# Kernel tuning notes

Hardware: AMD Instinct MI355X
Metric: run time of the kernel (lower is better)

## Reference

```python
import jax, jax.numpy as jnp
from jax import lax
import numpy as np

D_MODEL = 2048
BATCH = 2
SEQ = 4096
DEPTH = 1
DEC_BATCH = 32
DEC_SEQ = 1
PAST_LEN = 16384
PAGE_SIZE = 128

ATT_HEADS = 8
ATT_KV_HEADS = 2
ATT_HEAD_DIM = 128
ATT_WIDTH = ATT_HEADS * ATT_HEAD_DIM
ATT_KV_WIDTH = ATT_KV_HEADS * ATT_HEAD_DIM
ATT_SCALE = ATT_HEAD_DIM ** -0.5
IDX_HEADS = 16
IDX_DIM = 64
IDX_SCALE = (IDX_HEADS * IDX_DIM) ** -0.5
TOPK_MAX = 256
Q_BLOCK = 128
ML_HEADS = 4
ML_QK_DIM = 128
ML_V_DIM = 256
ML_WIDTH = ML_HEADS * ML_V_DIM
ML_CHUNK = 64
MIX_WIDTH = ATT_WIDTH + ML_WIDTH
RMS_EPS = 1e-6
IN_SIZES = (ATT_WIDTH, ATT_KV_WIDTH, ATT_KV_WIDTH, IDX_HEADS * IDX_DIM, IDX_DIM, IDX_HEADS, ATT_WIDTH,
            ML_HEADS * ML_QK_DIM, ML_HEADS * ML_QK_DIM, ML_WIDTH, ML_HEADS, ML_HEADS, ML_WIDTH, ML_WIDTH)
IN_WIDTH = sum(IN_SIZES)


def rmsnorm(x, w):
    xf = x.astype(jnp.float32)
    y = xf * lax.rsqrt(jnp.mean(xf * xf, axis=-1, keepdims=True) + RMS_EPS) * w.astype(jnp.float32)
    return y.astype(x.dtype)


def project(h, w_in, b_i, b_f):
    B, T, _ = h.shape
    split_points = [int(s) for s in np.cumsum(IN_SIZES)[:-1]]
    (aq, ak, av, iq, ik, iw, az, mq, mk, mv, mi, mf, mo, mz) = jnp.split(h @ w_in, split_points, axis=-1)
    f32 = jnp.float32
    return dict(
        q=aq.reshape(B, T, ATT_HEADS, ATT_HEAD_DIM),
        k=ak.reshape(B, T, ATT_KV_HEADS, ATT_HEAD_DIM),
        v=av.reshape(B, T, ATT_KV_HEADS, ATT_HEAD_DIM),
        qi=iq.reshape(B, T, IDX_HEADS, IDX_DIM),
        ki=ik,
        wi=iw,
        az=az,
        mq=mq.reshape(B, T, ML_HEADS, ML_QK_DIM),
        mk=mk.reshape(B, T, ML_HEADS, ML_QK_DIM) * (ML_QK_DIM ** -0.5),
        mv=mv.reshape(B, T, ML_HEADS, ML_V_DIM),
        ig=mi.astype(f32) + b_i.astype(f32),
        lf=jax.nn.log_sigmoid(mf.astype(f32) + b_f.astype(f32)),
        mo=mo, mz=mz)


def indexer_scores(qi, ki, wi):
    s = jax.nn.relu(jnp.einsum('bqhd,bld->bqlh', qi.astype(jnp.float32), ki.astype(jnp.float32)))
    return jnp.einsum('bqlh,bqh->bql', s, wi.astype(jnp.float32)) * IDX_SCALE


def sparse_attend(q, kg, vg, valid):
    B, Q = q.shape[:2]
    G = ATT_HEADS // ATT_KV_HEADS
    qg = q.reshape(B, Q, ATT_KV_HEADS, G, ATT_HEAD_DIM).astype(jnp.float32)
    logits = jnp.einsum('bqhgd,bqjhd->bqhgj', qg, kg.astype(jnp.float32)) * ATT_SCALE
    logits = jnp.where(valid[:, :, None, None, :], logits, -jnp.inf)
    p = jax.nn.softmax(logits, axis=-1)
    o = jnp.einsum('bqhgj,bqjhd->bqhgd', p, vg.astype(jnp.float32))
    return o.reshape(B, Q, ATT_WIDTH)


def gather_rows(a, idx):
    return jax.vmap(lambda aa, ii: aa[ii])(a, idx)


def dsa_prompt(q, k, v, qi, ki, wi):
    B, S = q.shape[:2]
    topk = min(TOPK_MAX, S // 4)
    nb = S // Q_BLOCK
    key_pos = jnp.arange(S)

    def block(args):
        i, qb, qib, wib = args
        pos = i * Q_BLOCK + jnp.arange(Q_BLOCK)
        scores = indexer_scores(qib, ki, wib)
        scores = jnp.where((key_pos[None, :] <= pos[:, None])[None], scores, -jnp.inf)
        _, idx = lax.top_k(scores, topk)
        valid = idx <= pos[None, :, None]
        return sparse_attend(qb, gather_rows(k, idx), gather_rows(v, idx), valid)

    qb = q.reshape(B, nb, Q_BLOCK, ATT_HEADS, ATT_HEAD_DIM).swapaxes(0, 1)
    qib = qi.reshape(B, nb, Q_BLOCK, IDX_HEADS, IDX_DIM).swapaxes(0, 1)
    wib = wi.reshape(B, nb, Q_BLOCK, IDX_HEADS).swapaxes(0, 1)
    out = lax.map(block, (jnp.arange(nb), qb, qib, wib))
    return out.swapaxes(0, 1).reshape(B, S, ATT_WIDTH)


def dsa_sample(q, k_new, v_new, qi, ki_new, wi, cache_k, cache_v, cache_ik, page_table):
    Bd, T = q.shape[:2]
    past = page_table.shape[1] * PAGE_SIZE
    L = past + T
    topk = min(TOPK_MAX, L // 4)
    ki_past = cache_ik[page_table].reshape(Bd, past, IDX_DIM)
    ki_all = jnp.concatenate([ki_past, ki_new.astype(ki_past.dtype)], axis=1)
    scores = indexer_scores(qi, ki_all, wi)
    pos = past + jnp.arange(T)
    scores = jnp.where((jnp.arange(L)[None, :] <= pos[:, None])[None], scores, -jnp.inf)
    _, idx = lax.top_k(scores, topk)
    valid = idx <= pos[None, :, None]
    in_past = idx < past
    ip = jnp.minimum(idx, past - 1)
    phys = jax.vmap(lambda pt, ii: pt[ii])(page_table, ip // PAGE_SIZE)
    off = ip % PAGE_SIZE
    inew = jnp.clip(idx - past, 0, T - 1)
    kg = jnp.where(in_past[..., None, None], cache_k[phys, off], gather_rows(k_new.astype(cache_k.dtype), inew))
    vg = jnp.where(in_past[..., None, None], cache_v[phys, off], gather_rows(v_new.astype(cache_v.dtype), inew))
    return sparse_attend(q, kg, vg, valid)


def mlstm_chunk(carry, xs):
    C, n, m = carry
    q, k, v, ig, lf = xs
    L = q.shape[2]
    b = jnp.cumsum(lf, axis=-1)
    causal = jnp.tril(jnp.ones((L, L), dtype=bool))
    log_d = jnp.where(causal, b[..., :, None] - b[..., None, :] + ig[..., None, :], -jnp.inf)
    log_a = b + m[..., None]
    m_t = jnp.maximum(log_a, jnp.max(log_d, axis=-1))
    d = jnp.exp(log_d - m_t[..., None])
    a = jnp.exp(log_a - m_t)
    s = jnp.einsum('bhtd,bhsd->bhts', q, k) * d
    num = a[..., None] * jnp.einsum('bhvd,bhtd->bhtv', C, q) + jnp.einsum('bhts,bhsv->bhtv', s, v)
    den = a * jnp.einsum('bhd,bhtd->bht', n, q) + jnp.sum(s, axis=-1)
    h = num / jnp.maximum(jnp.abs(den), jnp.exp(-m_t))[..., None]
    m_new = m_t[..., -1]
    w = jnp.exp(b[..., -1:] - b + ig - m_new[..., None])
    a_end = a[..., -1]
    C_new = a_end[..., None, None] * C + jnp.einsum('bhs,bhsv,bhsd->bhvd', w, v, k)
    n_new = a_end[..., None] * n + jnp.einsum('bhs,bhsd->bhd', w, k)
    return (C_new, n_new, m_new), h


def mlstm_run(q, k, v, ig, lf, C0, n0, m0, chunk):
    B, T, H, _ = q.shape
    nc = T // chunk
    f32 = jnp.float32
    seq4 = lambda a: a.astype(f32).reshape(B, nc, chunk, H, a.shape[-1]).transpose(1, 0, 3, 2, 4)
    seq3 = lambda a: a.astype(f32).reshape(B, nc, chunk, H).transpose(1, 0, 3, 2)
    (C, n, m), h = lax.scan(mlstm_chunk, (C0.astype(f32), n0.astype(f32), m0.astype(f32)),
                            (seq4(q), seq4(k), seq4(v), seq3(ig), seq3(lf)))
    h = h.transpose(1, 0, 3, 2, 4).reshape(B, T, H, ML_V_DIM)
    return h, C, n, m


def merge(x, att_o, p, h_ml, ml_norm_w, w_out):
    B, T, _ = x.shape
    a = att_o.astype(x.dtype) * jax.nn.silu(p['az'])
    hn = h_ml * lax.rsqrt(jnp.mean(h_ml * h_ml, axis=-1, keepdims=True) + RMS_EPS)
    hn = hn * ml_norm_w.astype(jnp.float32).reshape(ML_HEADS, ML_V_DIM)
    mo = hn.reshape(B, T, ML_WIDTH).astype(x.dtype) * jax.nn.sigmoid(p['mo']) * jax.nn.silu(p['mz'])
    return x + jnp.concatenate([a, mo], axis=-1) @ w_out


def setup_inputs(seed: int = 0) -> dict:
    key = jax.random.key(seed)
    ks = jax.random.split(key, 20)
    n_pages = PAST_LEN // PAGE_SIZE
    used = DEC_BATCH * n_pages
    n_pool = used + max(1, used // 4)
    f32 = jnp.float32
    page_table = jax.random.permutation(ks[0], n_pool)[:used].reshape(DEC_BATCH, n_pages).astype(jnp.int32)
    return {
        'x_prompt': jax.random.normal(ks[1], (BATCH, SEQ, D_MODEL), f32),
        'x_sample': jax.random.normal(ks[2], (DEC_BATCH, DEC_SEQ, D_MODEL), f32),
        'cache_k': jax.random.normal(ks[3], (DEPTH, n_pool, PAGE_SIZE, ATT_KV_HEADS, ATT_HEAD_DIM), f32),
        'cache_v': jax.random.normal(ks[4], (DEPTH, n_pool, PAGE_SIZE, ATT_KV_HEADS, ATT_HEAD_DIM), f32),
        'cache_idx_k': jax.random.normal(ks[5], (DEPTH, n_pool, PAGE_SIZE, IDX_DIM), f32),
        'state_C': 0.1 * jax.random.normal(ks[6], (DEPTH, DEC_BATCH, ML_HEADS, ML_V_DIM, ML_QK_DIM), f32),
        'state_n': 0.5 * jax.random.normal(ks[7], (DEPTH, DEC_BATCH, ML_HEADS, ML_QK_DIM), f32),
        'state_m': jax.random.normal(ks[8], (DEPTH, DEC_BATCH, ML_HEADS), f32),
        'page_table': page_table,
        'norm_w': 1.0 + 0.01 * jax.random.normal(ks[9], (DEPTH, D_MODEL), f32),
        'w_in': jax.random.normal(ks[10], (DEPTH, D_MODEL, IN_WIDTH), f32) * D_MODEL ** -0.5,
        'b_igate': 0.1 * jax.random.normal(ks[11], (DEPTH, ML_HEADS), f32),
        'b_fgate': 3.0 + 0.1 * jax.random.normal(ks[12], (DEPTH, ML_HEADS), f32),
        'ml_norm_w': 1.0 + 0.01 * jax.random.normal(ks[13], (DEPTH, ML_WIDTH), f32),
        'w_out': jax.random.normal(ks[14], (DEPTH, MIX_WIDTH, D_MODEL), f32) * MIX_WIDTH ** -0.5,
        'final_norm_w': 1.0 + 0.01 * jax.random.normal(ks[15], (D_MODEL,), f32),
    }


def reference(x_prompt, x_sample, cache_k, cache_v, cache_idx_k, state_C, state_n, state_m, page_table,
              norm_w, w_in, b_igate, b_fgate, ml_norm_w, w_out, final_norm_w):
    xp, xs = x_prompt, x_sample
    Bp = xp.shape[0]
    kp_l, vp_l, ikp_l, Cp_l, np_l, mp_l = [], [], [], [], [], []
    ks_l, vs_l, iks_l, Cs_l, ns_l, ms_l = [], [], [], [], [], []
    for l in range(DEPTH):
        p = project(rmsnorm(xp, norm_w[l]), w_in[l], b_igate[l], b_fgate[l])
        att = dsa_prompt(p['q'], p['k'], p['v'], p['qi'], p['ki'], p['wi'])
        zC = jnp.zeros((Bp, ML_HEADS, ML_V_DIM, ML_QK_DIM), jnp.float32)
        zn = jnp.zeros((Bp, ML_HEADS, ML_QK_DIM), jnp.float32)
        zm = jnp.zeros((Bp, ML_HEADS), jnp.float32)
        h_ml, C1, n1, m1 = mlstm_run(p['mq'], p['mk'], p['mv'], p['ig'], p['lf'], zC, zn, zm, ML_CHUNK)
        xp = merge(xp, att, p, h_ml, ml_norm_w[l], w_out[l])
        kp_l.append(p['k']); vp_l.append(p['v']); ikp_l.append(p['ki'])
        Cp_l.append(C1); np_l.append(n1); mp_l.append(m1)
        s = project(rmsnorm(xs, norm_w[l]), w_in[l], b_igate[l], b_fgate[l])
        att_s = dsa_sample(s['q'], s['k'], s['v'], s['qi'], s['ki'], s['wi'],
                           cache_k[l], cache_v[l], cache_idx_k[l], page_table)
        h_s, C2, n2, m2 = mlstm_run(s['mq'], s['mk'], s['mv'], s['ig'], s['lf'],
                                    state_C[l], state_n[l], state_m[l], xs.shape[1])
        xs = merge(xs, att_s, s, h_s, ml_norm_w[l], w_out[l])
        ks_l.append(s['k']); vs_l.append(s['v']); iks_l.append(s['ki'])
        Cs_l.append(C2); ns_l.append(n2); ms_l.append(m2)
    y_prompt = rmsnorm(xp, final_norm_w)
    y_sample = rmsnorm(xs, final_norm_w)
    return (y_prompt, y_sample,
            jnp.stack(kp_l), jnp.stack(vp_l), jnp.stack(ikp_l), jnp.stack(Cp_l), jnp.stack(np_l), jnp.stack(mp_l),
            jnp.stack(ks_l), jnp.stack(vs_l), jnp.stack(iks_l), jnp.stack(Cs_l), jnp.stack(ns_l), jnp.stack(ms_l))
```

## Files before the change

kernel.hip:

```cpp
#include <hip/hip_runtime.h>
#include <cstdio>
#include <cstdint>
namespace pg8 {
#define PG8_LAS __attribute__((address_space(3)))
typedef unsigned short bf16_t;
typedef short bf16x8 __attribute__((ext_vector_type(8)));
typedef float f32x4 __attribute__((ext_vector_type(4)));
typedef unsigned u32x4 __attribute__((ext_vector_type(4)));
constexpr int BM = 256, BK = 64, HALF = 128, HTB = HALF * BK * 2  , STAGE_BYTES = 8 * HTB, NXCD = 8, WGM = 8;

__host__ __device__ __forceinline__ int lds_byte(int r, int c) { const int st = (r >> 4) * 2 + (c >> 5), rr = r & 15, cc = c & 31, ob = rr * 64 + cc * 2; return st * 1024 + (ob ^ (((ob >> 9) & 1) << 5)); }
__host__ __device__ __forceinline__ void stage_rc(int b, int& R, int& C) { const int st = b / 1024, sb = b % 1024, swz = sb ^ (((sb >> 9) & 1) << 5); R = (st >> 1) * 16 + swz / 64; C = (st & 1) * 32 + (swz % 64) / 2; }
__host__ __device__ __forceinline__ int perm32(int rho) { const int n = rho >> 4, i = rho & 15; return 8 * (i >> 2) + 4 * n + (i & 3); }

struct Unit { int pm, pn; };
struct Gemm { const bf16_t* A; const bf16_t* Bt; int M, N, K; };

struct StaticOrder {
    int nM, nN, nwg, G, c;
    __host__ __device__ void init(int M, int N, int G_, int c_) { nM = M / BM; nN = N / BM; nwg = nM * nN; G = G_; c = c_; }
    __host__ __device__ bool next(int i, Unit& u) const {
        const long L = (long)i * G + c; if (L >= nwg) return false;
        int wgid = (int)L; { const int q = nwg / NXCD, r = nwg % NXCD, xcd = wgid % NXCD, off = wgid / NXCD; wgid = (xcd < r ? xcd * (q + 1) : r * (q + 1) + (xcd - r) * q) + off; }
        const int nig = WGM * nN, gid = wgid / nig, fm = gid * WGM, gsz = (nM - fm) < WGM ? (nM - fm) : WGM;
// ... 389 lines not shown
#pragma unroll
        for (int j = 0; j < 4; ++j) o[64 * j] = (v4u){0u, 0u, 0u, 0u}; }
}

__device__ __forceinline__ float log_sigmoidf_(float x) { return fminf(x, 0.f) - log1pf(__expf(-fabsf(x))); }
struct EpiIn {
    static constexpr bool PERM = true, AFTER_DRAIN = false;
    bf16* P; float* out; float* WI; float* IG; float* LF; bf16* KIB; const float* b_i; const float* b_f; bf16* KVC;
    __device__ __forceinline__ void operator()(const pg8::f32x4 (&acc)[2][2][4][2], const pg8::Unit& u, int wr, int wc, int fr, int fq) const {
        const int row0 = u.pm * 256 + wr * 64 + fr, g8 = wc * 32 + 8 * fq, col0 = u.pn * 256 + g8;
        const float sc = (u.pn == PN_MK0 || u.pn == PN_MK1) ? MK_SCALE : 1.f;
#pragma unroll
        for (int ai = 0; ai < 2; ++ai)
#pragma unroll
            for (int m = 0; m < 4; ++m) {
                const int row = row0 + ai * 128 + m * 16;
                if (row < MROWS) {
                    bf16* rowp = P + (size_t)row * NPAD + col0;
#pragma unroll
                    for (int bj = 0; bj < 2; ++bj) { const f32x4 v0 = acc[ai][bj][m][0] * sc, v1 = acc[ai][bj][m][1] * sc;
                        v4u w; w.x = pg8::cvt_pk_bf16(v0[0], v0[1]); w.y = pg8::cvt_pk_bf16(v0[2], v0[3]); w.z = pg8::cvt_pk_bf16(v1[0], v1[1]); w.w = pg8::cvt_pk_bf16(v1[2], v1[3]);
                        *(v4u*)(rowp + bj * 128) = w; }
                    if (u.pn == PN_K || u.pn == PN_V) {
                        float* dst = (row < MP) ? out + (u.pn == PN_K ? O_KP : O_VP) + (size_t)row * 256 : out + (u.pn == PN_K ? O_KS : O_VS) + (size_t)(row - MP) * 256;
#pragma unroll
                        for (int bj = 0; bj < 2; ++bj) { *(f32x4*)(dst + g8 + bj * 128) = acc[ai][bj][m][0]; *(f32x4*)(dst + g8 + bj * 128 + 4) = acc[ai][bj][m][1]; }
                        if (row < MP) {
#pragma unroll
                            for (int bj = 0; bj < 2; ++bj) { const f32x4 v0 = acc[ai][bj][m][0], v1 = acc[ai][bj][m][1];
                                v4u w; w.x = pg8::cvt_pk_bf16(v0[0], v0[1]); w.y = pg8::cvt_pk_bf16(v0[2], v0[3]); w.z = pg8::cvt_pk_bf16(v1[0], v1[1]); w.w = pg8::cvt_pk_bf16(v1[2], v1[3]);
                                *(v4u*)(KVC + ((size_t)(((row >> 12) * 2 + bj) * SEQ + (row & 4095))) * 256 + (u.pn == PN_V ? 128 : 0) + g8) = w; }
                        }
                    }
                    if (u.pn == PN_MISC) {
                        const f32x4 v0 = acc[ai][0][m][0], v1 = acc[ai][0][m][1];
                        if (g8 < 64) {
                            float* dst = (row < MP) ? out + O_IKP + (size_t)row * 64 : out + O_IKS + (size_t)(row - MP) * 64;
                            *(f32x4*)(dst + g8) = v0; *(f32x4*)(dst + g8 + 4) = v1;
                            v4u w; w.x = pg8::cvt_pk_bf16(v0[0], v0[1]); w.y = pg8::cvt_pk_bf16(v0[2], v0[3]); w.z = pg8::cvt_pk_bf16(v1[0], v1[1]); w.w = pg8::cvt_pk_bf16(v1[2], v1[3]);
                            *(v4u*)(KIB + (size_t)row * 64 + g8) = w;
                        } else if (g8 < 80) {
                            *(f32x4*)(WI + (size_t)row * 16 + (g8 - 64)) = v0; *(f32x4*)(WI + (size_t)row * 16 + (g8 - 64) + 4) = v1;
                        } else if (g8 == 80) {
                            f32x4 ig, lf;
#pragma unroll
                            for (int j = 0; j < 4; ++j) { ig[j] = v0[j] + b_i[j]; lf[j] = log_sigmoidf_(v1[j] + b_f[j]); }
                            *(f32x4*)(IG + (size_t)row * 4) = ig; *(f32x4*)(LF + (size_t)row * 4) = lf;
                        }
                    }
                }
            }
    }
};
constexpr int P2_NS = 128, P2_WA = 3;
constexpr int IXPAD = 32;
constexpr int RPQ = 2192;
template <int MODE>
__device__ __forceinline__ void p2_indexer(Frame& F) {
    const int lane = F.lane, r = lane & 31, hh = lane >> 5;
    LAS float* wl = (LAS float*)(F.lds + 32 * RPQ);
    constexpr int TPB = 128 * 129 / 2, VPB = TPB + 128 * IXPAD, VTOT = 2 * VPB;
    const int ns = (F.G == 256) ? P2_NS : 0;
    auto cumw = [&](int i) -> long { return i < ns ? (long)i * P2_WA : (long)ns * P2_WA + (long)(i - ns) * 16; };
    const long totw = cumw(F.G);
    const int lo = (int)((long)VTOT * cumw(blockIdx.x) / totw), hi = (int)((long)VTOT * cumw(blockIdx.x + 1) / totw);
    int idx = lo;
    while (idx < hi) {
        const int b = idx / VPB, rr = idx % VPB;
        int qt = (int)((sqrtf((float)((2 * IXPAD + 1) * (2 * IXPAD + 1)) + 8.f * (float)rr) - (float)(2 * IXPAD + 1)) * 0.5f);
        while (qt * (qt + 1) / 2 + IXPAD * qt > rr) --qt;
        while ((qt + 1) * (qt + 2) / 2 + IXPAD * (qt + 1) <= rr) ++qt;
        const int off = rr - (qt * (qt + 1) / 2 + IXPAD * qt);
        const int rowend = idx - off + IXPAD + qt + 1;
        const int kt0 = off > IXPAD ? off - IXPAD : 0;
        const int nk = (rowend < hi ? rowend : hi) - (idx - off + IXPAD + kt0);
        idx = rowend;
        if (nk <= 0) continue;
        const int qrow0 = b * SEQ + 32 * qt;
        __syncthreads();
#pragma unroll
        for (int i = 0; i < 8; ++i) { const int ch = F.tid + 512 * i, row = ch >> 7, c16 = ch & 127;
            const v4u v = *(const GAS v4u*)(F.P + (size_t)(qrow0 + row) * NPAD + C_IQ + 8 * c16);
            *(LAS v4u*)(F.lds + row * RPQ + 16 * c16) = v; }
        __syncthreads();
        { const int q = F.tid >> 4, d4 = (F.tid & 15) * 4;
          const float* wi = F.WI + (size_t)(qrow0 + q) * 16;
          float a0 = 0.f, a1 = 0.f, a2 = 0.f, a3 = 0.f;
#pragma unroll
          for (int h = 0; h < 16; ++h) { const float w = wi[h]; const v2u x = *(LAS v2u*)(F.lds + q * RPQ + (h * 64 + d4) * 2);
              a0 += w * bflo(x.x); a1 += w * bfhi(x.x); a2 += w * bflo(x.y); a3 += w * bfhi(x.y); }
          v2u o; o.x = cvt2(a0, a1); o.y = cvt2(a2, a3); *(LAS v2u*)(F.lds + q * RPQ + (1024 + d4) * 2) = o;
          wl[q * 17 + (F.tid & 15)] = wi[F.tid & 15]; }
        __syncthreads();
        LAS unsigned char* qb = F.lds + r * RPQ + 16 * hh;
#define IX_LDB(dst, off) do { _Pragma("unroll") for (int s_ = 0; s_ < 4; ++s_) dst[s_] = *(LAS bf16x8*)(qb + (off) + 32 * s_); } while (0)
#define IX_LDA(dst, kt_) do { const bf16* ap_ = F.KIB + (size_t)(b * SEQ + 32 * (kt_) + r) * 64 + 8 * hh; _Pragma("unroll") for (int s_ = 0; s_ < 4; ++s_) dst[s_] = *(const GAS bf16x8*)(ap_ + 16 * s_); } while (0)
        bf16x8 A[4], An[4];
        if (F.wave < nk) IX_LDA(A, kt0 + F.wave);
        for (int kk = F.wave; kk < nk; kk += NWAVES) {
            const int kt = kt0 + kk;
            asm volatile("" ::: "memory");
            if (kk + NWAVES < nk) IX_LDA(An, kt + NWAVES);
            bf16x8 Ba[4], Bb[4];
            IX_LDB(Ba, 2048);
            IX_LDB(Bb, 0);
            f32x16 acc = zero16();
#pragma unroll
// ... 47 lines not shown
    if (F.wave == 0) { R.ig = F.IG[(size_t)(row0 + F.lane) * 4 + h]; R.lf = F.LF[(size_t)(row0 + F.lane) * 4 + h]; }
#pragma unroll
    for (int i = 0; i < 2; ++i) { const int ch = F.tid + 512 * i, s = ch >> 4, c16 = ch & 15; R.k[i] = *(const GAS v4u*)(F.P + (size_t)(row0 + s) * NPAD + C_MK + h * 128 + 8 * c16); }
#pragma unroll
    for (int i = 0; i < 4; ++i) { const int ch = F.tid + 512 * i, s = ch >> 5, c16 = ch & 31; R.v[i] = *(const GAS v4u*)(F.P + (size_t)(row0 + s) * NPAD + C_MV + h * 256 + 8 * c16); }
}
__device__ __forceinline__ void p2_mlstm_a(Frame& F, int unit, const MlaRegs& R, int next_unit, MlaRegs& Rn) {
    const int lane = F.lane, hh = lane >> 5;
    LAS float* wl = (LAS float*)(F.lds + ML_WOFF);
    __syncthreads();
    if (F.wave == 0) {
        float bc = R.lf;
#pragma unroll
        for (int o = 1; o < 64; o <<= 1) { const float t = __shfl_up(bc, o); if (lane >= o) bc += t; }
        const float g = R.ig - bc, G = wave_max(g);
        wl[lane] = __expf(g - G);
        if (lane == 63) { F.CHG[unit] = G; F.CHG[512 + unit] = bc; }
    }
    __syncthreads();
#pragma unroll
    for (int i = 0; i < 2; ++i) { const int ch = F.tid + 512 * i, s = ch >> 4, c16 = ch & 15;
        const v4u v = R.k[i]; const float ws = wl[s];
        v4u o; o.x = cvt2(bflo(v.x) * ws, bfhi(v.x) * ws); o.y = cvt2(bflo(v.y) * ws, bfhi(v.y) * ws); o.z = cvt2(bflo(v.z) * ws, bfhi(v.z) * ws); o.w = cvt2(bflo(v.w) * ws, bfhi(v.w) * ws);
        *(LAS v4u*)(F.lds + ML_KOFF + s * RPK + 16 * c16) = o; }
#pragma unroll
    for (int i = 0; i < 4; ++i) { const int ch = F.tid + 512 * i, s = ch >> 5, c16 = ch & 31;
        *(LAS v4u*)(F.lds + ML_VOFF + s * RPV + 16 * c16) = R.v[i]; }
    if (next_unit >= 0) p2_mlstm_a_load(F, next_unit, Rn);
    __syncthreads();
    if (F.tid < 128) { float a = 0.f;
#pragma unroll 8
        for (int s = 0; s < 64; ++s) a += bf1(*(LAS bf16*)(F.lds + ML_KOFF + s * RPK + 2 * F.tid));
        F.UN[(size_t)unit * 128 + F.tid] = a; }
    const int blk = (lane >> 4) & 1;
    bf16x8 Af[4];
#pragma unroll
    for (int ks = 0; ks < 4; ++ks) Af[ks] = cat8(tr_read4(F.lds + ML_VOFF, 16 * ks + 8 * hh, 32 * F.wave + 16 * blk, RPV, lane), tr_read4(F.lds + ML_VOFF, 16 * ks + 8 * hh + 4, 32 * F.wave + 16 * blk, RPV, lane));
    LAS unsigned char* ut = F.lds + 59392 + F.wave * 8704;
#pragma unroll
    for (int dt = 0; dt < 4; ++dt) {
        f32x16 acc = zero16();
#pragma unroll
        for (int ks = 0; ks < 4; ++ks) {
            const bf16x8 Bf = cat8(tr_read4(F.lds + ML_KOFF, 16 * ks + 8 * hh, 32 * dt + 16 * blk, RPK, lane), tr_read4(F.lds + ML_KOFF, 16 * ks + 8 * hh + 4, 32 * dt + 16 * blk, RPK, lane));
            acc = MFMA32(Af[ks], Bf, acc);
        }
#pragma unroll
        for (int i = 0; i < 16; ++i) *(LAS bf16*)(ut + ((i & 3) + 8 * (i >> 2) + 4 * hh) * 272 + (32 * dt + (lane & 31)) * 2) = (bf16)f2bf(acc[i]);
    }
    bf16* upb = (bf16*)F.UP + (size_t)unit * 32768 + (size_t)(32 * F.wave) * 128;
#pragma unroll
    for (int i = 0; i < 8; ++i) { const int row = (lane >> 4) + 4 * i; *(GAS v4u*)(upb + row * 128 + 8 * (lane & 15)) = *(LAS v4u*)(ut + row * 272 + 16 * (lane & 15)); }
}
constexpr int MA_HALF = 57600;
__device__ __forceinline__ void p2_mlstm_a2(Frame& F, int unitA, int unitB) {
    const int lane = F.lane, hh = lane >> 5, half = F.wave >> 2, hw = F.wave & 3, htid = F.tid & 255;
    const int unit = half ? unitB : unitA; const bool act = unit >= 0; const int uu = act ? unit : 0;
    const int c = uu & 63, h = (uu >> 6) & 3, b = uu >> 8, row0 = b * SEQ + 64 * c;
    LAS unsigned char* LB = F.lds + half * MA_HALF;
    LAS float* wl = (LAS float*)(LB + ML_WOFF);
    float ig = 0.f, lf = 0.f;
    if (hw == 0) { ig = F.IG[(size_t)(row0 + lane) * 4 + h]; lf = F.LF[(size_t)(row0 + lane) * 4 + h]; }
    v4u kr[4], vr[8];
#pragma unroll
    for (int i = 0; i < 4; ++i) { const int ch = htid + 256 * i, s = ch >> 4, c16 = ch & 15; kr[i] = *(const GAS v4u*)(F.P + (size_t)(row0 + s) * NPAD + C_MK + h * 128 + 8 * c16); }
#pragma unroll
    for (int i = 0; i < 8; ++i) { const int ch = htid + 256 * i, s = ch >> 5, c16 = ch & 31; vr[i] = *(const GAS v4u*)(F.P + (size_t)(row0 + s) * NPAD + C_MV + h * 256 + 8 * c16); }
    __syncthreads();
    if (hw == 0) {
        float bc = lf;
#pragma unroll
        for (int o = 1; o < 64; o <<= 1) { const float t = __shfl_up(bc, o); if (lane >= o) bc += t; }
        const float g = ig - bc, G = wave_max(g);
        wl[lane] = __expf(g - G);
        if (lane == 63 && act) { F.CHG[unit] = G; F.CHG[512 + unit] = bc; }
    }
    __syncthreads();
#pragma unroll
    for (int i = 0; i < 4; ++i) { const int ch = htid + 256 * i, s = ch >> 4, c16 = ch & 15;
        const v4u v = kr[i]; const float ws = wl[s];
        v4u o; o.x = cvt2(bflo(v.x) * ws, bfhi(v.x) * ws); o.y = cvt2(bflo(v.y) * ws, bfhi(v.y) * ws); o.z = cvt2(bflo(v.z) * ws, bfhi(v.z) * ws); o.w = cvt2(bflo(v.w) * ws, bfhi(v.w) * ws);
        *(LAS v4u*)(LB + ML_KOFF + s * RPK + 16 * c16) = o; }
#pragma unroll
    for (int i = 0; i < 8; ++i) { const int ch = htid + 256 * i, s = ch >> 5, c16 = ch & 31; *(LAS v4u*)(LB + ML_VOFF + s * RPV + 16 * c16) = vr[i]; }
    __syncthreads();
    if (htid < 128 && act) { float a = 0.f;
#pragma unroll 8
        for (int s = 0; s < 64; ++s) a += bf1(*(LAS bf16*)(LB + ML_KOFF + s * RPK + 2 * htid));
        F.UN[(size_t)unit * 128 + htid] = a; }
    const int blk = (lane >> 4) & 1;
    bf16x8 Af[2][4];
#pragma unroll
    for (int rb = 0; rb < 2; ++rb)
#pragma unroll
        for (int ks = 0; ks < 4; ++ks) Af[rb][ks] = cat8(tr_read4(LB + ML_VOFF, 16 * ks + 8 * hh, 64 * hw + 32 * rb + 16 * blk, RPV, lane), tr_read4(LB + ML_VOFF, 16 * ks + 8 * hh + 4, 64 * hw + 32 * rb + 16 * blk, RPV, lane));
    __syncthreads();
    LAS unsigned char* ut = LB + ML_VOFF + hw * 8704;
#pragma unroll
    for (int rb = 0; rb < 2; ++rb) {
#pragma unroll
        for (int dt = 0; dt < 4; ++dt) {
            f32x16 acc = zero16();
#pragma unroll
            for (int ks = 0; ks < 4; ++ks) {
                const bf16x8 Bf = cat8(tr_read4(LB + ML_KOFF, 16 * ks + 8 * hh, 32 * dt + 16 * blk, RPK, lane), tr_read4(LB + ML_KOFF, 16 * ks + 8 * hh + 4, 32 * dt + 16 * blk, RPK, lane));
                acc = MFMA32(Af[rb][ks], Bf, acc);
            }
#pragma unroll
            for (int i = 0; i < 16; ++i) *(LAS bf16*)(ut + ((i & 3) + 8 * (i >> 2) + 4 * hh) * 272 + (32 * dt + (lane & 31)) * 2) = (bf16)f2bf(acc[i]);
        }
        if (act) { bf16* upb = (bf16*)F.UP + (size_t)unit * 32768 + (size_t)(64 * hw + 32 * rb) * 128;
#pragma unroll
            for (int i = 0; i < 8; ++i) { const int row = (lane >> 4) + 4 * i; *(GAS v4u*)(upb + row * 128 + 8 * (lane & 15)) = *(LAS v4u*)(ut + row * 272 + 16 * (lane & 15)); } }
    }
}
__device__ __forceinline__ void p2_mlstm_a_all(Frame& F) {
    for (int u = blockIdx.x; u < 512; u += 2 * F.G) p2_mlstm_a2(F, u, (u + F.G < 512) ? u + F.G : -1);
    __syncthreads();
}

__device__ __forceinline__ void p2_sample_scores(Frame& F) {
    const int lane = F.lane, c = lane & 31, hh = lane >> 5;
    const int nsw = (F.G == 256) ? P2_NS : F.G;
    if ((int)blockIdx.x >= nsw) return;
    const int gw = blockIdx.x * NWAVES + F.wave, NGW = nsw * NWAVES;
    for (int task = gw; task < MS * NPAGES; task += NGW) {
        const int s = task >> 7, pg = task & 127;
        bf16x8 qB[4];
        { const bf16* qp = F.P + (size_t)(MP + s) * NPAD + C_IQ + (c & 15) * 64 + 8 * hh;
#pragma unroll
          for (int k = 0; k < 4; ++k) { const v4u x = *(const GAS v4u*)(qp + 16 * k); qB[k] = __builtin_bit_cast(bf16x8, (c < 16) ? x : (v4u){0u, 0u, 0u, 0u}); } }
        const float w = (c < 16) ? F.WI[(size_t)(MP + s) * 16 + (c & 15)] : 0.f;
        const int page = F.page_table[s * NPAGES + pg];
        const float* pb = F.cache_ik + (size_t)page * PAGE * 64 + 4 * lane;
        LAS unsigned char* wb = F.lds + F.wave * 8704;
        f32x4 Ac[8], An[8];
#pragma unroll
        for (int i = 0; i < 8; ++i) Ac[i] = __builtin_nontemporal_load((const GAS f32x4*)(pb + 256 * i));
#pragma unroll 1
        for (int kb = 0; kb < 4; ++kb) {
            if (kb < 3) {
#pragma unroll
                for (int i = 0; i < 8; ++i) An[i] = __builtin_nontemporal_load((const GAS f32x4*)(pb + (kb + 1) * 2048 + 256 * i)); }
#pragma unroll
            for (int i = 0; i < 8; ++i) *(LAS f32x4*)(wb + (4 * i + (lane >> 4)) * 272 + (lane & 15) * 16) = Ac[i];
            f32x16 acc = zero16();
#pragma unroll
            for (int k = 0; k < 4; ++k) { const f32x4 a0 = *(LAS f32x4*)(wb + c * 272 + (16 * k + 8 * hh) * 4), a1 = *(LAS f32x4*)(wb + c * 272 + (16 * k + 8 * hh) * 4 + 16);
                v4u a; a.x = cvt2(a0.x, a0.y); a.y = cvt2(a0.z, a0.w); a.z = cvt2(a1.x, a1.y); a.w = cvt2(a1.z, a1.w);
                acc = MFMA32(__builtin_bit_cast(bf16x8, a), qB[k], acc); }
#pragma unroll
            for (int i = 0; i < 16; ++i) acc[i] = row16_sum(w * fmaxf(acc[i], 0.f));
            if (c == 0) { float* dst = F.SS + (size_t)s * SSP + pg * PAGE + 32 * kb + 4 * hh;
#pragma unroll
                for (int g = 0; g < 4; ++g) *(f32x4*)(dst + 8 * g) = (f32x4){acc[4 * g], acc[4 * g + 1], acc[4 * g + 2], acc[4 * g + 3]}; }
#pragma unroll
            for (int j = 0; j < 8; ++j) Ac[j] = An[j];
        }
        if (pg == 0) {
            const float kn = F.out[O_IKS + (size_t)s * 64 + lane];
            const bf16* qp = F.P + (size_t)(MP + s) * NPAD + C_IQ;
            float sc = 0.f;
#pragma unroll
            for (int h = 0; h < 16; ++h) { const float a = wave_sum(bf1(qp[h * 64 + lane]) * bf1((bf16)f2bf(kn))); sc += F.WI[(size_t)(MP + s) * 16 + h] * fmaxf(a, 0.f); }
            if (lane == 0) F.SS[(size_t)s * SSP + PAST] = sc;
        }
    }
}

__device__ __forceinline__ void p2_phase(Frame& F) {
    REPEAT(21) { REP_BAR(); p2_sample_scores(F); REP_BAR(); }
    REPEAT(22) { REP_BAR(); p2_mlstm_a_all(F); REP_BAR(); }
    REPEAT(23) { REP_BAR(); p2_indexer<0>(F); REP_BAR(); }
}
__device__ __forceinline__ unsigned fkey(float f) { const unsigned u = __builtin_bit_cast(unsigned, f); return (u & 0x80000000u) ? ~u : (u | 0x80000000u); }
#define CNT8(c0, c1, c2, c3, u, o, cand) do { unsigned long long t0_, t1_, t2_, t3_, t4_, t5_, t6_, t7_; \
  asm volatile("v_cmp_ge_u32_e64 %4, %12, %20\n\tv_cmp_ge_u32_e64 %5, %13, %20\n\tv_cmp_ge_u32_e64 %6, %14, %20\n\tv_cmp_ge_u32_e64 %7, %15, %20\n\t" \
               "v_cmp_ge_u32_e64 %8, %16, %20\n\tv_cmp_ge_u32_e64 %9, %17, %20\n\tv_cmp_ge_u32_e64 %10, %18, %20\n\tv_cmp_ge_u32_e64 %11, %19, %20\n\t" \
               "v_addc_co_u32_e64 %0, %4, %0, 0, %4\n\tv_addc_co_u32_e64 %1, %5, %1, 0, %5\n\tv_addc_co_u32_e64 %2, %6, %2, 0, %6\n\tv_addc_co_u32_e64 %3, %7, %3, 0, %7\n\t" \
               "v_addc_co_u32_e64 %0, %8, %0, 0, %8\n\tv_addc_co_u32_e64 %1, %9, %1, 0, %9\n\tv_addc_co_u32_e64 %2, %10, %2, 0, %10\n\tv_addc_co_u32_e64 %3, %11, %3, 0, %11" \
    : "+v"(c0), "+v"(c1), "+v"(c2), "+v"(c3), "=&s"(t0_), "=&s"(t1_), "=&s"(t2_), "=&s"(t3_), "=&s"(t4_), "=&s"(t5_), "=&s"(t6_), "=&s"(t7_) \
    : "v"(u[o]), "v"(u[(o) + 1]), "v"(u[(o) + 2]), "v"(u[(o) + 3]), "v"(u[(o) + 4]), "v"(u[(o) + 5]), "v"(u[(o) + 6]), "v"(u[(o) + 7]), "s"(cand)); } while (0)
template <int J, unsigned M> __device__ __forceinline__ void bt_stage(unsigned (&A)[32]) {
#pragma unroll
    for (int k0 = 0; k0 < 16; ++k0) { const int k = (k0 & (J - 1)) | ((k0 & ~(J - 1)) << 1);
        const unsigned t = (A[k] ^ (A[k + J] >> J)) & M; A[k] ^= t; A[k + J] ^= (t << J); }
}
__device__ __forceinline__ void bt32(unsigned (&A)[32]) { bt_stage<16, 0x0000FFFFu>(A); bt_stage<8, 0x00FF00FFu>(A); bt_stage<4, 0x0F0F0F0Fu>(A); bt_stage<2, 0x33333333u>(A); bt_stage<1, 0x55555555u>(A); }
__device__ __forceinline__ void p3_select_load(Frame& F, int b, int pos, unsigned (&v)[32]) {
    const int lane = F.lane, ngl = (((pos + 128) >> 7) + 7) >> 3;
    const unsigned* src = (const unsigned*)((const unsigned short*)F.SC + (size_t)(b * SEQ + pos) * SCPH) + lane;
#pragma unroll
    for (int g = 0; g < 4; ++g) {
        if (g < ngl) {
#pragma unroll
            for (int k = 0; k < 8; ++k) v[8 * g + k] = src[64 * (8 * g + k)];
        } else {
#pragma unroll
            for (int k = 0; k < 8; ++k) v[8 * g + k] = 0u;
        }
    }
}
__device__ __forceinline__ void p3_select_put(Frame& F, int pos, const unsigned (&v)[32]) {
    const int lane = F.lane, ngl = (((pos + 128) >> 7) + 7) >> 3;
    LAS unsigned* wl = (LAS unsigned*)(F.lds + F.wave * 17408) + lane;
#pragma unroll
    for (int g = 0; g < 4; ++g) if (g < ngl) {
#pragma unroll
        for (int k = 0; k < 8; ++k) { const int i = 8 * g + k, k0 = 128 * i + 2 * lane; const unsigned x = v[i];
            const unsigned key = x ^ ((((x >> 15) & 0x00010001u) * 0xFFFFu) | 0x80008000u);
// ... 697 lines not shown
    if (tid == 0) F.out[O_MSS + s * 4 + h] = mt;
    __syncthreads();
    float hv = (tid < 256) ? hl[tid] : 0.f;
    const float w2 = wave_sum(hv * hv);
    if (lane == 0) red[F.wave] = w2;
    __syncthreads();
    float tot = 0.f;
#pragma unroll
    for (int i = 0; i < NWAVES; ++i) tot += red[i];
    const float rs = 1.f / sqrtf(tot * (1.f / 256.f) + RMS_EPS);
    if (tid < 256) {
        const float mo = bf1(F.P[row * NPAD + C_MO + h * 256 + tid]), mz = bf1(F.P[row * NPAD + C_MZ + h * 256 + tid]);
        F.MIX[row * DM + 1024 + h * 256 + tid] = (bf16)f2bf(hv * rs * F.ml_norm_w[h * 256 + tid] * sigmoidf_(mo) * siluf_(mz));
    }
}
__device__ __forceinline__ void p4_phase(Frame& F) {
    const int j = blockIdx.x;
    if (F.G == 256) {
        REPEAT(41) { REP_BAR(); if (j >= 224) p4_sample_attn(F, 255 - j); else if (j >= 96) p4_sample_mlstm(F, (223 - j) >> 2, (223 - j) & 3); REP_BAR(); }
        const bool mfirst = ((j >> 3) & 1) && DUP_SUB == 0;
        if (mfirst) { __syncthreads(); p4_mlstm_c2(F, j, j + 256); __syncthreads(); }
        for (int uu_ = 0, nu_ = (DUP_SUB == 42) ? 2 * F.two : 2; uu_ < nu_; ++uu_) { if (DUP_SUB == 42 && (uu_ & 1) == 0) xcd_barrier(*F.bar); p4_attn_unit(F, (j & 3) * 128 + ((uu_ & 1) ? (j >> 2) : 127 - (j >> 2))); }
        if (DUP_SUB == 42) xcd_barrier(*F.bar);
        if (!mfirst) {
        REPEAT(43) { REP_BAR(); p4_mlstm_c2(F, j, j + 256); REP_BAR(); }
        }
    } else {
        for (int s = j; s < MS; s += F.G) p4_sample_attn(F, s);
        for (int t = j; t < MS * 4; t += F.G) p4_sample_mlstm(F, t >> 2, t & 3);
        for (int u = j; u < 512; u += F.G) p4_attn_unit(F, u);
        for (int u = j; u < 512; u += 2 * F.G) p4_mlstm_c2(F, u, (u + F.G < 512) ? u + F.G : -1);
    }
}

struct EpiOut {
    static constexpr bool PERM = false, AFTER_DRAIN = false;
    const float* x; float* y;
    __device__ __forceinline__ void operator()(const pg8::f32x4 (&acc)[2][2][4][2], const pg8::Unit& u, int wr, int wc, int fr, int fq) const {
        const int row0 = u.pm * 256 + wr * 64 + fr, col0 = u.pn * 256 + wc * 32 + 4 * fq;
#pragma unroll
        for (int ai = 0; ai < 2; ++ai)
#pragma unroll
            for (int m = 0; m < 4; ++m) { const size_t o = (size_t)(row0 + ai * 128 + m * 16) * DM + col0;
#pragma unroll
                for (int bj = 0; bj < 2; ++bj)
#pragma unroll
                    for (int n = 0; n < 2; ++n) *(f32x4*)(y + o + bj * 128 + n * 16) = acc[ai][bj][m][n] + *(const f32x4*)(x + o + bj * 128 + n * 16); }
    }
};
__device__ __forceinline__ void p5_sample_out(Frame& F, int j) {
    const int lane = F.lane, r = lane & 31, hh = lane >> 5, w = F.wave;
    f32x16 acc = zero16();
    const bf16* ap = F.MIX + (size_t)(MP + r) * DM + 256 * w + 8 * hh; const bf16* bp = F.WOUTT + (size_t)(32 * j + r) * DM + 256 * w + 8 * hh;
#pragma unroll
    for (int ks = 0; ks < 16; ++ks) acc = MFMA32(*(const GAS bf16x8*)(ap + 16 * ks), *(const GAS bf16x8*)(bp + 16 * ks), acc);
    LAS float* pl = (LAS float*)F.lds;
    __syncthreads();
#pragma unroll
    for (int i = 0; i < 16; ++i) pl[(w * 32 + (i & 3) + 8 * (i >> 2) + 4 * hh) * 33 + r] = acc[i];
    __syncthreads();
    const int row = F.tid >> 4, c2 = (F.tid & 15) * 2;
    float s0 = 0.f, s1 = 0.f;
#pragma unroll
    for (int ww = 0; ww < NWAVES; ++ww) { s0 += pl[(ww * 32 + row) * 33 + c2]; s1 += pl[(ww * 32 + row) * 33 + c2 + 1]; }
    const f32x2 xs = *(const GAS f32x2*)(F.x_sample + (size_t)row * DM + 32 * j + c2);
    *(GAS f32x2*)(F.out + O_YS + (size_t)row * DM + 32 * j + c2) = (f32x2){s0 + xs.x, s1 + xs.y};
    __syncthreads();
}
struct EpiOutF {
    static constexpr bool PERM = false, AFTER_DRAIN = true;
    const float* x; float* y; const float* fw; float* xch; unsigned* cnt;
    __device__ __forceinline__ void fused(pg8::f32x4 (&acc)[2][2][4][2], const pg8::Unit& u, int wr, int wc, int fr, int fq, PG8_LAS unsigned char* lds, int wid, int lane) const {
        const int col0 = u.pn * 256 + wc * 32 + 4 * fq, tid = wid * 64 + lane;
        LAS float* T = (LAS float*)lds; LAS float* R = (LAS float*)(lds + 4096);
#pragma unroll
        for (int ai = 0; ai < 2; ++ai) {
            f32x4 xv[4][2][2];
#pragma unroll
            for (int m = 0; m < 4; ++m) { const size_t off = (size_t)(u.pm * 256 + ai * 128 + wr * 64 + m * 16 + fr) * DM + col0;
#pragma unroll
                for (int bj = 0; bj < 2; ++bj)
#pragma unroll
                    for (int n = 0; n < 2; ++n) xv[m][bj][n] = __builtin_nontemporal_load((const f32x4*)(x + off + bj * 128 + n * 16)); }
#pragma unroll
            for (int m = 0; m < 4; ++m) { const int row = ai * 128 + wr * 64 + m * 16 + fr;
                float s = 0.f;
#pragma unroll
                for (int bj = 0; bj < 2; ++bj)
#pragma unroll
                    for (int n = 0; n < 2; ++n) { const f32x4 v = acc[ai][bj][m][n] + xv[m][bj][n]; acc[ai][bj][m][n] = v; s += (v[0] * v[0] + v[1] * v[1]) + (v[2] * v[2] + v[3] * v[3]); }
                s += __shfl_xor(s, 16); s += __shfl_xor(s, 32);
                if (fq == 0) T[row * 4 + wc] = s; }
        }
        __syncthreads();
        float* slot = xch + (size_t)(u.pm * 8) * 256 + tid;
        if (tid < 256) { const f32x4 t4 = *(LAS f32x4*)(T + tid * 4); __hip_atomic_store(slot + u.pn * 256, (t4[0] + t4[1]) + (t4[2] + t4[3]), __ATOMIC_RELAXED, __HIP_MEMORY_SCOPE_AGENT); }
        asm volatile("s_waitcnt vmcnt(0)" ::: "memory");
        __syncthreads();
        if (tid == 0) {
            unsigned* c = cnt + 64 * u.pm;
            __hip_atomic_fetch_add(c, 1u, __ATOMIC_RELAXED, __HIP_MEMORY_SCOPE_AGENT);
            unsigned sp = 0;
            while (__hip_atomic_load(c, __ATOMIC_RELAXED, __HIP_MEMORY_SCOPE_AGENT) < 8u) { __builtin_amdgcn_s_sleep(1); if (++sp > (1u << 18)) break; }
        }
        __syncthreads();
        if (tid < 256) { float tot = 0.f;
#pragma unroll
            for (int pn = 0; pn < 8; ++pn) tot += __hip_atomic_load(slot + pn * 256, __ATOMIC_RELAXED, __HIP_MEMORY_SCOPE_AGENT);
            R[tid] = 1.f / sqrtf(tot * (1.f / DM) + RMS_EPS); }
        __syncthreads();
        f32x4 fwv[2][2];
#pragma unroll
        for (int bj = 0; bj < 2; ++bj)
#pragma unroll
            for (int n = 0; n < 2; ++n) fwv[bj][n] = *(const f32x4*)(fw + col0 + bj * 128 + n * 16);
#pragma unroll
        for (int ai = 0; ai < 2; ++ai)
#pragma unroll
            for (int m = 0; m < 4; ++m) { const int row = ai * 128 + wr * 64 + m * 16 + fr; const size_t off = (size_t)(u.pm * 256 + row) * DM + col0; const float rs = R[row];
#pragma unroll
                for (int bj = 0; bj < 2; ++bj)
#pragma unroll
                    for (int n = 0; n < 2; ++n) *(f32x4*)(y + off + bj * 128 + n * 16) = acc[ai][bj][m][n] * rs * fwv[bj][n]; }
    }
};
__device__ __forceinline__ void final_norm_row(float* rowp, const float* fw, int lane) {
    GAS f32x4* xr = (GAS f32x4*)rowp + lane; const GAS f32x4* wr = (const GAS f32x4*)fw + lane;
    f32x4 v[8], wv[8]; float s = 0.f;
#pragma unroll
    for (int i = 0; i < 8; ++i) { v[i] = xr[64 * i]; wv[i] = wr[64 * i]; }
#pragma unroll
    for (int i = 0; i < 8; ++i) s += (v[i].x * v[i].x + v[i].y * v[i].y) + (v[i].z * v[i].z + v[i].w * v[i].w);
    const float rstd = 1.f / sqrtf(wave_sum(s) * (1.f / DM) + RMS_EPS);
#pragma unroll
    for (int i = 0; i < 8; ++i) { const f32x4 ww = wv[i]; xr[64 * i] = (f32x4){v[i].x * rstd * ww.x, v[i].y * rstd * ww.y, v[i].z * rstd * ww.z, v[i].w * rstd * ww.w}; }
}
__device__ __forceinline__ void p5_phase(Frame& F) {
    pg8::Gemm g{F.MIX, F.WOUTT, MP, DM, DM}; pg8::StaticOrder S; S.init(MP, DM, F.G, (int)blockIdx.x);
    if (F.G == 256) {
        EpiOutF E{F.x_prompt, F.out + O_Y, F.final_norm_w, F.XCH, F.ctl + CW_PCNT};
        pg8::gemm_phase<EpiOutF, pg8::StaticOrder, false, true>(F.lds, g, S, E);
        __syncthreads();
    } else {
        EpiOut E{F.x_prompt, F.out + O_Y};
        pg8::gemm_phase<EpiOut, pg8::StaticOrder, true, true>(F.lds, g, S, E);
    }
    for (int j = blockIdx.x; j < 64; j += F.G) {
        p5_sample_out(F, j);
        if (F.G == 256) {
            LAS unsigned* flag = (LAS unsigned*)(F.lds + 40960);
            VM_WAIT(); __syncthreads();
            if (F.tid == 0) {
                __builtin_amdgcn_fence(__ATOMIC_RELEASE, "agent"); VM_WAIT();
                const unsigned old = __hip_atomic_fetch_add(F.ctl + CW_SCNT, 1u, __ATOMIC_RELAXED, __HIP_MEMORY_SCOPE_AGENT);
                if (old == 63u) { __builtin_amdgcn_fence(__ATOMIC_ACQUIRE, "agent"); VM_WAIT(); }
                *flag = (old == 63u) ? 1u : 0u;
            }
            __syncthreads();
            if (*flag) for (int rr = F.wave; rr < MS; rr += NWAVES) final_norm_row(F.out + O_YS + (size_t)rr * DM, F.final_norm_w, F.lane);
            __syncthreads();
        }
    }
}
__device__ __forceinline__ void p6_phase(Frame& F) {
    const int gw = blockIdx.x * NWAVES + F.wave, NGW = F.G * NWAVES;
    for (int m = gw; m < MROWS; m += NGW) final_norm_row((m < MP) ? F.out + O_Y + (size_t)m * DM : F.out + O_YS + (size_t)(m - MP) * DM, F.final_norm_w, F.lane);
}
__device__ __forceinline__ void p1_phase(Frame& F) {
    pg8::Gemm g{F.XN, F.WINT, MPAD, NPAD, DM}; pg8::StaticOrder S; S.init(MPAD, NPAD, F.G, (int)blockIdx.x);
    EpiIn E{F.P, F.out, F.WI, F.IG, F.LF, F.KIB, F.b_i, F.b_f, F.KVC};
    pg8::gemm_phase<EpiIn, pg8::StaticOrder, true, true>(F.lds, g, S, E);
}
#ifndef MK_N_LAUNCHES
#define MK_N_LAUNCHES 1
#endif
constexpr int N_PHASES = 7;
struct Args { const void* in[16]; float* out; unsigned char* ws; int ph_lo, ph_hi, two, pad; };
__global__ void __launch_bounds__(NTHR, 2) mk_fwd(Args args) {
    extern __shared__ __attribute__((aligned(16))) unsigned char lds[];
    Frame F;
    F.lds = (LAS unsigned char*)lds;
    F.tid = threadIdx.x; F.lane = F.tid & 63; F.wave = __builtin_amdgcn_readfirstlane(F.tid >> 6);
    F.G = gridDim.x; { const int bx = blockIdx.x; F.vcu = (F.G % 8 == 0) ? (bx % 8) * (F.G / 8) + bx / 8 : bx; }
    unsigned char* ws = args.ws;
    F.x_prompt = (const float*)args.in[0]; F.x_sample = (const float*)args.in[1]; F.cache_k = (const float*)args.in[2]; F.cache_v = (const float*)args.in[3];
    F.cache_ik = (const float*)args.in[4]; F.state_C = (const float*)args.in[5]; F.state_n = (const float*)args.in[6]; F.state_m = (const float*)args.in[7];
    F.page_table = (const int*)args.in[8]; F.norm_w = (const float*)args.in[9]; F.w_in = (const float*)args.in[10]; F.b_i = (const float*)args.in[11];
    F.b_f = (const float*)args.in[12]; F.ml_norm_w = (const float*)args.in[13]; F.w_out = (const float*)args.in[14]; F.final_norm_w = (const float*)args.in[15];
    F.out = args.out; F.two = args.two;
    F.WINT = (bf16*)(ws + WS_WINT); F.WOUTT = (bf16*)(ws + WS_WOUTT); F.XN = (bf16*)(ws + WS_XN); F.P = (bf16*)(ws + WS_P); F.KIB = (bf16*)(ws + WS_KIB);
    F.MIX = (bf16*)(ws + WS_MIX); F.CST = (bf16*)(ws + WS_CST);
    F.WI = (float*)(ws + WS_WI); F.IG = (float*)(ws + WS_IG); F.LF = (float*)(ws + WS_LF); F.UN = (float*)(ws + WS_UN); F.CHG = (float*)(ws + WS_CHG);
    F.NST = (float*)(ws + WS_NST); F.MST = (float*)(ws + WS_MST); F.SS = (float*)(ws + WS_SS); F.SC = (float*)(ws + WS_SC2); F.UP = (float*)(ws + WS_UP);
    F.BMT = (unsigned*)(ws + WS_BMT2); F.SIDX = (int*)(ws + WS_SIDX); F.XCH = (float*)(ws + WS_XCH); F.KVC = (bf16*)(ws + WS_KVC); F.ctl = (unsigned*)(ws + WS_CTL);
    volatile LAS unsigned* MISC = (volatile LAS unsigned*)(F.lds + MISC_OFF);
    for (int u = F.tid; u < (LDS_BYTES - MISC_OFF) / 4; u += NTHR) MISC[u] = 0u;
    __syncthreads();
    const int lo = args.ph_lo, hi = args.ph_hi;
    XcdBarrier bar; bar.bar = (unsigned*)(ws + WS_CTL) + CW_BAR; bar.x = 0; bar.st = nullptr;
    if (hi - lo > 1) bar = xcd_barrier_post((unsigned*)(ws + WS_CTL) + CW_BAR, MISC + 8);
#ifndef ONLY_PH
#define ONLY_PH -1
#endif
    F.bar = &bar;
#define IN(k) ((ONLY_PH < 0 || ONLY_PH == (k)) && lo <= (k) && (k) < hi)
#define SEAM(k) do { if (IN(k) && IN((k) + 1)) xcd_barrier(bar); } while (0)

#ifndef DUP_PH
#define DUP_PH -1
#endif
#define RUN_PHASE(k, call) do { if (IN(k)) { call; if (DUP_PH == (k)) { xcd_barrier(bar); call; } } } while (0)
    RUN_PHASE(0, p0_prologue(F));
// ... 37 lines not shown
```

Measured before the change: 637.0 us.

## Prefetch loads across mLSTM, indexer-score, sample-out and final-norm paths

Replaces the paired two-unit mLSTM chunk routine with a software-pipelined loop that loads the next unit's registers while computing the current one, using helpers p2_mlstm_a_load and p2_mlstm_a whose definitions are not visible here. The sample-score loop now prefetches the next page_table entry and loads all 32 page vectors up front instead of double-buffering in groups of 8. The sample output projection issues all its global loads before the MFMA chain, and the final sample RMSNorm batches four rows per wave with the norm weights loaded once. It also raises the indexer work-weight ratio for sample-score blocks. The aim is to hide memory latency and rebalance work, in exchange for much higher register pressure that could reduce occupancy.

```diff
diff --git a/kernel.hip b/kernel.hip
--- a/kernel.hip
+++ b/kernel.hip
@@ -465,7 +465,7 @@
             }
     }
 };
-constexpr int P2_NS = 128, P2_WA = 3;
+constexpr int P2_NS = 128, P2_WA = 5;
 constexpr int IXPAD = 32;
 constexpr int RPQ = 2192;
 template <int MODE>
@@ -619,71 +619,16 @@
 #pragma unroll
     for (int i = 0; i < 8; ++i) { const int row = (lane >> 4) + 4 * i; *(GAS v4u*)(upb + row * 128 + 8 * (lane & 15)) = *(LAS v4u*)(ut + row * 272 + 16 * (lane & 15)); }
 }
-constexpr int MA_HALF = 57600;
-__device__ __forceinline__ void p2_mlstm_a2(Frame& F, int unitA, int unitB) {
-    const int lane = F.lane, hh = lane >> 5, half = F.wave >> 2, hw = F.wave & 3, htid = F.tid & 255;
-    const int unit = half ? unitB : unitA; const bool act = unit >= 0; const int uu = act ? unit : 0;
-    const int c = uu & 63, h = (uu >> 6) & 3, b = uu >> 8, row0 = b * SEQ + 64 * c;
-    LAS unsigned char* LB = F.lds + half * MA_HALF;
-    LAS float* wl = (LAS float*)(LB + ML_WOFF);
-    float ig = 0.f, lf = 0.f;
-    if (hw == 0) { ig = F.IG[(size_t)(row0 + lane) * 4 + h]; lf = F.LF[(size_t)(row0 + lane) * 4 + h]; }
-    v4u kr[4], vr[8];
-#pragma unroll
-    for (int i = 0; i < 4; ++i) { const int ch = htid + 256 * i, s = ch >> 4, c16 = ch & 15; kr[i] = *(const GAS v4u*)(F.P + (size_t)(row0 + s) * NPAD + C_MK + h * 128 + 8 * c16); }
-#pragma unroll
-    for (int i = 0; i < 8; ++i) { const int ch = htid + 256 * i, s = ch >> 5, c16 = ch & 31; vr[i] = *(const GAS v4u*)(F.P + (size_t)(row0 + s) * NPAD + C_MV + h * 256 + 8 * c16); }
-    __syncthreads();
-    if (hw == 0) {
-        float bc = lf;
-#pragma unroll
-        for (int o = 1; o < 64; o <<= 1) { const float t = __shfl_up(bc, o); if (lane >= o) bc += t; }
-        const float g = ig - bc, G = wave_max(g);
-        wl[lane] = __expf(g - G);
-        if (lane == 63 && act) { F.CHG[unit] = G; F.CHG[512 + unit] = bc; }
-    }
-    __syncthreads();
-#pragma unroll
-    for (int i = 0; i < 4; ++i) { const int ch = htid + 256 * i, s = ch >> 4, c16 = ch & 15;
-        const v4u v = kr[i]; const float ws = wl[s];
-        v4u o; o.x = cvt2(bflo(v.x) * ws, bfhi(v.x) * ws); o.y = cvt2(bflo(v.y) * ws, bfhi(v.y) * ws); o.z = cvt2(bflo(v.z) * ws, bfhi(v.z) * ws); o.w = cvt2(bflo(v.w) * ws, bfhi(v.w) * ws);
-        *(LAS v4u*)(LB + ML_KOFF + s * RPK + 16 * c16) = o; }
-#pragma unroll
-    for (int i = 0; i < 8; ++i) { const int ch = htid + 256 * i, s = ch >> 5, c16 = ch & 31; *(LAS v4u*)(LB + ML_VOFF + s * RPV + 16 * c16) = vr[i]; }
-    __syncthreads();
-    if (htid < 128 && act) { float a = 0.f;
-#pragma unroll 8
-        for (int s = 0; s < 64; ++s) a += bf1(*(LAS bf16*)(LB + ML_KOFF + s * RPK + 2 * htid));
-        F.UN[(size_t)unit * 128 + htid] = a; }
-    const int blk = (lane >> 4) & 1;
-    bf16x8 Af[2][4];
-#pragma unroll
-    for (int rb = 0; rb < 2; ++rb)
-#pragma unroll
-        for (int ks = 0; ks < 4; ++ks) Af[rb][ks] = cat8(tr_read4(LB + ML_VOFF, 16 * ks + 8 * hh, 64 * hw + 32 * rb + 16 * blk, RPV, lane), tr_read4(LB + ML_VOFF, 16 * ks + 8 * hh + 4, 64 * hw + 32 * rb + 16 * blk, RPV, lane));
-    __syncthreads();
-    LAS unsigned char* ut = LB + ML_VOFF + hw * 8704;
-#pragma unroll
-    for (int rb = 0; rb < 2; ++rb) {
-#pragma unroll
-        for (int dt = 0; dt < 4; ++dt) {
-            f32x16 acc = zero16();
-#pragma unroll
-            for (int ks = 0; ks < 4; ++ks) {
-                const bf16x8 Bf = cat8(tr_read4(LB + ML_KOFF, 16 * ks + 8 * hh, 32 * dt + 16 * blk, RPK, lane), tr_read4(LB + ML_KOFF, 16 * ks + 8 * hh + 4, 32 * dt + 16 * blk, RPK, lane));
-                acc = MFMA32(Af[rb][ks], Bf, acc);
-            }
-#pragma unroll
-            for (int i = 0; i < 16; ++i) *(LAS bf16*)(ut + ((i & 3) + 8 * (i >> 2) + 4 * hh) * 272 + (32 * dt + (lane & 31)) * 2) = (bf16)f2bf(acc[i]);
-        }
-        if (act) { bf16* upb = (bf16*)F.UP + (size_t)unit * 32768 + (size_t)(64 * hw + 32 * rb) * 128;
-#pragma unroll
-            for (int i = 0; i < 8; ++i) { const int row = (lane >> 4) + 4 * i; *(GAS v4u*)(upb + row * 128 + 8 * (lane & 15)) = *(LAS v4u*)(ut + row * 272 + 16 * (lane & 15)); } }
-    }
-}
 __device__ __forceinline__ void p2_mlstm_a_all(Frame& F) {
-    for (int u = blockIdx.x; u < 512; u += 2 * F.G) p2_mlstm_a2(F, u, (u + F.G < 512) ? u + F.G : -1);
-    __syncthreads();
+    MlaRegs Ra, Rb;
+    int u = blockIdx.x;
+    if (u < 512) p2_mlstm_a_load(F, u, Ra);
+#pragma unroll 1
+    for (; u < 512; u += 2 * F.G) {
+        const int u1 = u + F.G, u2 = u + 2 * F.G;
+        p2_mlstm_a(F, u, Ra, (u1 < 512) ? u1 : -1, Rb);
+        if (u1 < 512) p2_mlstm_a(F, u1, Rb, (u2 < 512) ? u2 : -1, Ra);
+    }
 }
 
 __device__ __forceinline__ void p2_sample_scores(Frame& F) {
@@ -691,6 +636,7 @@
     const int nsw = (F.G == 256) ? P2_NS : F.G;
     if ((int)blockIdx.x >= nsw) return;
     const int gw = blockIdx.x * NWAVES + F.wave, NGW = nsw * NWAVES;
+    int page_nx = (gw < MS * NPAGES) ? F.page_table[(gw >> 7) * NPAGES + (gw & 127)] : 0;
     for (int task = gw; task < MS * NPAGES; task += NGW) {
         const int s = task >> 7, pg = task & 127;
         bf16x8 qB[4];
@@ -698,19 +644,17 @@
 #pragma unroll
           for (int k = 0; k < 4; ++k) { const v4u x = *(const GAS v4u*)(qp + 16 * k); qB[k] = __builtin_bit_cast(bf16x8, (c < 16) ? x : (v4u){0u, 0u, 0u, 0u}); } }
         const float w = (c < 16) ? F.WI[(size_t)(MP + s) * 16 + (c & 15)] : 0.f;
-        const int page = F.page_table[s * NPAGES + pg];
+        const int page = page_nx;
+        { const int tn = task + NGW; page_nx = (tn < MS * NPAGES) ? F.page_table[(tn >> 7) * NPAGES + (tn & 127)] : 0; }
         const float* pb = F.cache_ik + (size_t)page * PAGE * 64 + 4 * lane;
         LAS unsigned char* wb = F.lds + F.wave * 8704;
-        f32x4 Ac[8], An[8];
-#pragma unroll
-        for (int i = 0; i < 8; ++i) Ac[i] = __builtin_nontemporal_load((const GAS f32x4*)(pb + 256 * i));
-#pragma unroll 1
+        f32x4 Pg[32];
+#pragma unroll
+        for (int i = 0; i < 32; ++i) Pg[i] = __builtin_nontemporal_load((const GAS f32x4*)(pb + 256 * i));
+#pragma unroll
         for (int kb = 0; kb < 4; ++kb) {
-            if (kb < 3) {
-#pragma unroll
-                for (int i = 0; i < 8; ++i) An[i] = __builtin_nontemporal_load((const GAS f32x4*)(pb + (kb + 1) * 2048 + 256 * i)); }
-#pragma unroll
-            for (int i = 0; i < 8; ++i) *(LAS f32x4*)(wb + (4 * i + (lane >> 4)) * 272 + (lane & 15) * 16) = Ac[i];
+#pragma unroll
+            for (int i = 0; i < 8; ++i) *(LAS f32x4*)(wb + (4 * i + (lane >> 4)) * 272 + (lane & 15) * 16) = Pg[8 * kb + i];
             f32x16 acc = zero16();
 #pragma unroll
             for (int k = 0; k < 4; ++k) { const f32x4 a0 = *(LAS f32x4*)(wb + c * 272 + (16 * k + 8 * hh) * 4), a1 = *(LAS f32x4*)(wb + c * 272 + (16 * k + 8 * hh) * 4 + 16);
@@ -721,8 +665,6 @@
             if (c == 0) { float* dst = F.SS + (size_t)s * SSP + pg * PAGE + 32 * kb + 4 * hh;
 #pragma unroll
                 for (int g = 0; g < 4; ++g) *(f32x4*)(dst + 8 * g) = (f32x4){acc[4 * g], acc[4 * g + 1], acc[4 * g + 2], acc[4 * g + 3]}; }
-#pragma unroll
-            for (int j = 0; j < 8; ++j) Ac[j] = An[j];
         }
         if (pg == 0) {
             const float kn = F.out[O_IKS + (size_t)s * 64 + lane];
@@ -1526,8 +1468,12 @@
     const int lane = F.lane, r = lane & 31, hh = lane >> 5, w = F.wave;
     f32x16 acc = zero16();
     const bf16* ap = F.MIX + (size_t)(MP + r) * DM + 256 * w + 8 * hh; const bf16* bp = F.WOUTT + (size_t)(32 * j + r) * DM + 256 * w + 8 * hh;
-#pragma unroll
-    for (int ks = 0; ks < 16; ++ks) acc = MFMA32(*(const GAS bf16x8*)(ap + 16 * ks), *(const GAS bf16x8*)(bp + 16 * ks), acc);
+    bf16x8 af[16], bfr[16];
+#pragma unroll
+    for (int ks = 0; ks < 16; ++ks) { af[ks] = *(const GAS bf16x8*)(ap + 16 * ks); bfr[ks] = *(const GAS bf16x8*)(bp + 16 * ks); }
+    asm volatile("" ::: "memory"); __builtin_amdgcn_sched_barrier(0);
+#pragma unroll
+    for (int ks = 0; ks < 16; ++ks) acc = MFMA32(af[ks], bfr[ks], acc);
     LAS float* pl = (LAS float*)F.lds;
     __syncthreads();
 #pragma unroll
@@ -1631,7 +1577,25 @@
                 *flag = (old == 63u) ? 1u : 0u;
             }
             __syncthreads();
-            if (*flag) for (int rr = F.wave; rr < MS; rr += NWAVES) final_norm_row(F.out + O_YS + (size_t)rr * DM, F.final_norm_w, F.lane);
+            if (*flag) {
+                static_assert(MS == 4 * NWAVES, "4 sample rows per wave");
+                const GAS f32x4* wr = (const GAS f32x4*)F.final_norm_w + F.lane;
+                f32x4 v[4][8], wv[8];
+#pragma unroll
+                for (int q = 0; q < 4; ++q) { const GAS f32x4* xr = (const GAS f32x4*)(F.out + O_YS + (size_t)(F.wave + NWAVES * q) * DM) + F.lane;
+#pragma unroll
+                    for (int i = 0; i < 8; ++i) v[q][i] = xr[64 * i]; }
+#pragma unroll
+                for (int i = 0; i < 8; ++i) wv[i] = wr[64 * i];
+#pragma unroll
+                for (int q = 0; q < 4; ++q) { float ss = 0.f;
+#pragma unroll
+                    for (int i = 0; i < 8; ++i) ss += (v[q][i].x * v[q][i].x + v[q][i].y * v[q][i].y) + (v[q][i].z * v[q][i].z + v[q][i].w * v[q][i].w);
+                    const float rstd = 1.f / sqrtf(wave_sum(ss) * (1.f / DM) + RMS_EPS);
+                    GAS f32x4* xo = (GAS f32x4*)(F.out + O_YS + (size_t)(F.wave + NWAVES * q) * DM) + F.lane;
+#pragma unroll
+                    for (int i = 0; i < 8; ++i) xo[64 * i] = (f32x4){v[q][i].x * rstd * wv[i].x, v[q][i].y * rstd * wv[i].y, v[q][i].z * rstd * wv[i].z, v[q][i].w * rstd * wv[i].w}; }
+            }
             __syncthreads();
         }
     }
```

Result: no change. 625.7 us (-1.8%).
